# Optimization experiments

Measured on AMD Instinct MI355X. Metric: run time of the kernel, lower is better.

The kernel has to match this reference:

```python
import jax, jax.numpy as jnp
from jax import lax
import numpy as np

D_MODEL = 1024
BATCH = 2
SEQ = 8192
DEPTH = 2
DEC_BATCH = 32
DEC_SEQ = 64
PAST_LEN = 4096

CHUNK = 64
PLE_DIM = 256
D_FF = 4 * D_MODEL
RET_HEADS = 4
RET_DK = 128
RET_DV = 128
DN_HEADS = 4
DN_DK = 128
DN_DV = 128
CONV_W = 4
ROPE_BASE = 10000.0
EPS = 1e-6
RET_W = RET_HEADS * RET_DV
DN_W = DN_HEADS * DN_DV
MIX_W = RET_W + DN_W
DN_CONV_CH = DN_HEADS * (2 * DN_DK + DN_DV)
IN_COLS = 2 * RET_HEADS * RET_DK + RET_W + RET_W + DN_CONV_CH + DN_W + 2 * DN_HEADS


def _rmsnorm(x, g):
    xf = x.astype(jnp.float32)
    y = xf * lax.rsqrt(jnp.mean(xf * xf, axis=-1, keepdims=True) + EPS)
    return (y * g.astype(jnp.float32)).astype(x.dtype)


def _head_layernorm(o, g):
    mu = jnp.mean(o, axis=-1, keepdims=True)
    oc = o - mu
    var = jnp.mean(oc * oc, axis=-1, keepdims=True)
    return oc * lax.rsqrt(var + EPS) * g.astype(jnp.float32).reshape(o.shape[-2:])


def _l2norm(x):
    return x * lax.rsqrt(jnp.sum(x * x, axis=-1, keepdims=True) + EPS)


def _rope(x, pos):
    half = x.shape[-1] // 2
    inv = ROPE_BASE ** (-jnp.arange(half, dtype=jnp.float32) / half)
    ang = pos.astype(jnp.float32)[:, None] * inv[None, :]
    cos = jnp.cos(ang)[None, :, None, :]
    sin = jnp.sin(ang)[None, :, None, :]
    x1, x2 = x[..., :half], x[..., half:]
    return jnp.concatenate([x1 * cos - x2 * sin, x1 * sin + x2 * cos], axis=-1)


def _causal_conv(x, buf, w):
    T = x.shape[1]
    xp = jnp.concatenate([buf.astype(x.dtype), x], axis=1)
    y = xp[:, 0:T] * w[0]
    for i in range(1, CONV_W):
        y = y + xp[:, i:i + T] * w[i]
    return y, xp[:, -(CONV_W - 1):]


def _retention(q, k, v, s0):
    B, T, H, DK = q.shape
    DV = v.shape[-1]
    C = min(CHUNK, T)
    N = T // C
    log_gamma = jnp.log(1.0 - 2.0 ** (-5.0 - jnp.arange(H, dtype=jnp.float32)))
    idx = jnp.arange(C, dtype=jnp.float32)
    intra = jnp.exp(jnp.abs(idx[:, None] - idx[None, :])[None] * log_gamma[:, None, None])
    cross = jnp.exp((idx + 1.0)[None, :] * log_gamma[:, None])
    inject = jnp.exp((C - 1.0 - idx)[None, :] * log_gamma[:, None])
    carry = jnp.exp(C * log_gamma)
    qc = q.reshape(B, N, C, H, DK)
    kc = k.reshape(B, N, C, H, DK)
    vc = v.reshape(B, N, C, H, DV)
    scores = jnp.einsum('bnihd,bnjhd->bnhij', qc, kc) * intra
    o = jnp.einsum('bnhij,bnjhv->bnihv', scores, vc)
    u = jnp.einsum('bnjhd,bnjhv,hj->nbhdv', kc, vc, inject)

    def step(s, u_n):
        return s * carry[:, None, None] + u_n, s

    s_final, s_prev = lax.scan(step, s0, u)
    o = o + jnp.einsum('bnihd,nbhdv,hi->bnihv', qc, s_prev, cross)
    return o.reshape(B, T, H, DV), s_final


def _gated_delta(q, k, v, g, beta, s0):
    B, T, H, DK = q.shape
    DV = v.shape[-1]
    C = min(CHUNK, T)
    N = T // C

    def chunks(x):
        x = x.reshape((B, N, C, H) + x.shape[3:])
        return jnp.moveaxis(x, 3, 2)

    qc, kc, vc = chunks(q), chunks(k), chunks(v)
    gc = jnp.cumsum(chunks(g), axis=-1)
    bc = chunks(beta)
    idx = jnp.arange(C)
    causal = idx[:, None] >= idx[None, :]
    strict = idx[:, None] > idx[None, :]
    decay = jnp.exp(jnp.where(causal, gc[..., :, None] - gc[..., None, :], -jnp.inf))
    kb = kc * bc[..., None]
    a = jnp.where(strict, jnp.einsum('bnhid,bnhjd->bnhij', kb, kc) * decay, 0.0)
    lhs = a + jnp.eye(C, dtype=a.dtype)
    rhs = jnp.concatenate([vc * bc[..., None], kb * jnp.exp(gc)[..., None]], axis=-1)
    sol = lax.linalg.triangular_solve(lhs, rhs, left_side=True, lower=True, unit_diagonal=True)
    u, w = sol[..., :DV], sol[..., DV:]
    attn = jnp.einsum('bnhid,bnhjd->bnhij', qc, kc) * decay
    qg = qc * jnp.exp(gc)[..., None]
    kg = kc * jnp.exp(gc[..., -1:] - gc)[..., None]
    g_end = jnp.exp(gc[..., -1])
    xs = tuple(jnp.moveaxis(t, 1, 0) for t in (u, w, attn, qg, kg, g_end))

    def step(s, inp):
        u_n, w_n, attn_n, qg_n, kg_n, ge_n = inp
        v_new = u_n - jnp.einsum('bhcd,bhdv->bhcv', w_n, s)
        o_n = jnp.einsum('bhcd,bhdv->bhcv', qg_n, s) + jnp.einsum('bhij,bhjv->bhiv', attn_n, v_new)
        s = s * ge_n[..., None, None] + jnp.einsum('bhcd,bhcv->bhdv', kg_n, v_new)
        return s, o_n

    s_final, o = lax.scan(step, s0, xs)
    o = jnp.transpose(o, (1, 0, 3, 2, 4)).reshape(B, T, H, DV)
    return o, s_final


def _layer(h, p, conv_buf, s_ret, s_dn, pos0, norm1_g, w_in, conv_w, dt_bias, a_log, ret_norm_g,
           dn_norm_g, w_out, norm2_g, w_up, w_down, ple_proj, ple_norm_g, ple_gate_w, ple_gate_b):
    B, T, _ = h.shape
    f32 = jnp.float32
    xn = _rmsnorm(h, norm1_g)
    z = xn @ w_in
    sizes = [RET_HEADS * RET_DK, RET_HEADS * RET_DK, RET_W, RET_W, DN_CONV_CH, DN_W, DN_HEADS, DN_HEADS]
    offs = [int(o) for o in np.cumsum(sizes)[:-1]]
    q_a, k_a, v_a, g_a, qkv_b, g_b, b_b, a_b = jnp.split(z, offs, axis=-1)

    pos = pos0 + jnp.arange(T)
    q_a = _rope(q_a.reshape(B, T, RET_HEADS, RET_DK).astype(f32), pos)
    k_a = _rope(k_a.reshape(B, T, RET_HEADS, RET_DK).astype(f32), pos) * (RET_DK ** -0.5)
    v_a = v_a.reshape(B, T, RET_HEADS, RET_DV).astype(f32)
    o_a, s_ret_new = _retention(q_a, k_a, v_a, s_ret.astype(f32))
    o_a = _head_layernorm(o_a, ret_norm_g) * jax.nn.silu(g_a.astype(f32)).reshape(B, T, RET_HEADS, RET_DV)

    c, conv_new = _causal_conv(qkv_b, conv_buf, conv_w)
    c = jax.nn.silu(c.astype(f32))
    q_b, k_b, v_b = jnp.split(c, [DN_HEADS * DN_DK, 2 * DN_HEADS * DN_DK], axis=-1)
    q_b = _l2norm(q_b.reshape(B, T, DN_HEADS, DN_DK)) * (DN_DK ** -0.5)
    k_b = _l2norm(k_b.reshape(B, T, DN_HEADS, DN_DK))
    v_b = v_b.reshape(B, T, DN_HEADS, DN_DV)
    g = -jnp.exp(a_log.astype(f32)) * jax.nn.softplus(a_b.astype(f32) + dt_bias.astype(f32))
    beta = jax.nn.sigmoid(b_b.astype(f32))
    o_b, s_dn_new = _gated_delta(q_b, k_b, v_b, g, beta, s_dn.astype(f32))
    o_b = _rmsnorm(o_b, dn_norm_g) * jax.nn.silu(g_b.astype(f32)).reshape(B, T, DN_HEADS, DN_DV)

    mix = jnp.concatenate([o_a.reshape(B, T, RET_W), o_b.reshape(B, T, DN_W)], axis=-1).astype(h.dtype)
    h = h + mix @ w_out
    up = jax.nn.relu(_rmsnorm(h, norm2_g) @ w_up)
    h = h + (up * up) @ w_down
    gate = jax.nn.sigmoid(_rmsnorm(h, ple_norm_g) @ ple_gate_w + ple_gate_b)
    h = h + (p @ ple_proj) * gate
    return h, s_ret_new.astype(s_ret.dtype), s_dn_new.astype(s_dn.dtype), conv_new


def _trunk(x, p, conv_bufs, s_rets, s_dns, pos0, layer_weights, final_norm_g):
    h = x
    new_ret, new_dn, new_conv = [], [], []
    for l in range(DEPTH):
        lw = [wt[l] for wt in layer_weights]
        h, sr, sd, cb = _layer(h, p[l], conv_bufs[l], s_rets[l], s_dns[l], pos0, *lw)
        new_ret.append(sr)
        new_dn.append(sd)
        new_conv.append(cb)
    y = _rmsnorm(h, final_norm_g)
    return y, jnp.stack(new_ret), jnp.stack(new_dn), jnp.stack(new_conv)


def setup_inputs(seed: int = 0) -> dict:
    key = jax.random.key(seed)
    ks = jax.random.split(key, 24)
    f32 = jnp.float32

    def nrm(k, shape, scale):
        return jax.random.normal(k, shape, f32) * scale

    x_prompt = nrm(ks[0], (BATCH, SEQ, D_MODEL), 1.0)
    x_sample = nrm(ks[1], (DEC_BATCH, DEC_SEQ, D_MODEL), 1.0)
    p_prompt = nrm(ks[2], (DEPTH, BATCH, SEQ, PLE_DIM), 1.0)
    p_sample = nrm(ks[3], (DEPTH, DEC_BATCH, DEC_SEQ, PLE_DIM), 1.0)
    state_ret = nrm(ks[4], (DEPTH, DEC_BATCH, RET_HEADS, RET_DK, RET_DV), 0.1)
    state_delta = nrm(ks[5], (DEPTH, DEC_BATCH, DN_HEADS, DN_DK, DN_DV), 0.1)
    state_conv = nrm(ks[6], (DEPTH, DEC_BATCH, CONV_W - 1, DN_CONV_CH), 1.0)
    norm1_g = 1.0 + nrm(ks[7], (DEPTH, D_MODEL), 0.02)
    w_in = nrm(ks[8], (DEPTH, D_MODEL, IN_COLS), D_MODEL ** -0.5)
    conv_w = nrm(ks[9], (DEPTH, CONV_W, DN_CONV_CH), CONV_W ** -0.5)
    dt = jnp.exp(jax.random.uniform(ks[10], (DEPTH, DN_HEADS), f32, np.log(1e-3), np.log(1e-1)))
    dt_bias = dt + jnp.log(-jnp.expm1(-dt))
    a_log = jnp.log(jax.random.uniform(ks[11], (DEPTH, DN_HEADS), f32, 1.0, 16.0))
    ret_norm_g = 1.0 + nrm(ks[12], (DEPTH, RET_W), 0.02)
    dn_norm_g = 1.0 + nrm(ks[13], (DEPTH, DN_DV), 0.02)
    w_out = nrm(ks[14], (DEPTH, MIX_W, D_MODEL), MIX_W ** -0.5)
    norm2_g = 1.0 + nrm(ks[15], (DEPTH, D_MODEL), 0.02)
    w_up = nrm(ks[16], (DEPTH, D_MODEL, D_FF), D_MODEL ** -0.5)
    w_down = nrm(ks[17], (DEPTH, D_FF, D_MODEL), D_FF ** -0.5)
    ple_proj = nrm(ks[18], (DEPTH, PLE_DIM, D_MODEL), PLE_DIM ** -0.5)
    ple_norm_g = 1.0 + nrm(ks[19], (DEPTH, D_MODEL), 0.02)
    ple_gate_w = nrm(ks[20], (DEPTH, D_MODEL, D_MODEL), D_MODEL ** -0.5)
    ple_gate_b = nrm(ks[21], (DEPTH, D_MODEL), 0.01)
    final_norm_g = 1.0 + nrm(ks[22], (D_MODEL,), 0.02)
    return {'x_prompt': x_prompt, 'x_sample': x_sample, 'p_prompt': p_prompt, 'p_sample': p_sample,
            'state_ret': state_ret, 'state_delta': state_delta, 'state_conv': state_conv,
            'norm1_g': norm1_g, 'w_in': w_in, 'conv_w': conv_w, 'dt_bias': dt_bias, 'a_log': a_log,
            'ret_norm_g': ret_norm_g, 'dn_norm_g': dn_norm_g, 'w_out': w_out, 'norm2_g': norm2_g,
            'w_up': w_up, 'w_down': w_down, 'ple_proj': ple_proj, 'ple_norm_g': ple_norm_g,
            'ple_gate_w': ple_gate_w, 'ple_gate_b': ple_gate_b, 'final_norm_g': final_norm_g}


def reference(x_prompt, x_sample, p_prompt, p_sample, state_ret, state_delta, state_conv,
              norm1_g, w_in, conv_w, dt_bias, a_log, ret_norm_g, dn_norm_g, w_out, norm2_g,
              w_up, w_down, ple_proj, ple_norm_g, ple_gate_w, ple_gate_b, final_norm_g):
    layer_weights = (norm1_g, w_in, conv_w, dt_bias, a_log, ret_norm_g, dn_norm_g, w_out, norm2_g,
                     w_up, w_down, ple_proj, ple_norm_g, ple_gate_w, ple_gate_b)
    bp = x_prompt.shape[0]
    dt_ = x_prompt.dtype
    zero_ret = jnp.zeros((DEPTH, bp, RET_HEADS, RET_DK, RET_DV), dt_)
    zero_dn = jnp.zeros((DEPTH, bp, DN_HEADS, DN_DK, DN_DV), dt_)
    zero_conv = jnp.zeros((DEPTH, bp, CONV_W - 1, DN_CONV_CH), dt_)
    y_prompt, ret_p, dn_p, conv_p = _trunk(x_prompt, p_prompt, zero_conv, zero_ret, zero_dn, 0,
                                           layer_weights, final_norm_g)
    y_sample, ret_s, dn_s, conv_s = _trunk(x_sample, p_sample, state_conv, state_ret, state_delta, PAST_LEN,
                                           layer_weights, final_norm_g)
    return (y_prompt, y_sample, ret_p, dn_p, conv_p, ret_s, dn_s, conv_s)
```

## Files before the change

### kernel.hip

```cpp
#include <hip/hip_runtime.h>
#define ONE_LAUNCH 1
#include <hip/hip_bf16.h>
#include <hip/hip_cooperative_groups.h>
#include <cstdio>
namespace cg = cooperative_groups;

typedef unsigned short u16;
using bf16x8 = __attribute__((ext_vector_type(8))) short;
using bf16x4 = __attribute__((ext_vector_type(4))) short;
using f32x4 = __attribute__((ext_vector_type(4))) float;
using f32x16 = __attribute__((ext_vector_type(16))) float;
#define DEVI __device__ __forceinline__

constexpr int NTOK = 18432, NPR = 16384, DM = 1024, ZC = 4096;
constexpr int NTHR = 256;
constexpr int LDS_BYTES = 73728;
constexpr float EPS = 1e-6f;

constexpr size_t WT_IN = 0, WT_OUT = 4194304, WT_UP = 5242880, WT_DOWN = 9437184, WT_PROJ = 13631488,
                 WT_GATE = 13893632, WT_END = 14942208;
constexpr size_t OFF_WSM = WT_END * 2;
constexpr size_t OFF_XN = OFF_WSM + 65536;
constexpr size_t OFF_Z = OFF_XN + 37748736;
constexpr size_t OFF_UTD = OFF_Z + 150994944;
constexpr size_t OFF_ATT = OFF_UTD + 18874368;
constexpr size_t OFF_ZB = OFF_ATT + 18874368;
constexpr size_t OFF_ZS = OFF_ZB + 2654208;
constexpr size_t OFF_GE = OFF_ZS + 589824;
constexpr size_t OFF_BAR = OFF_GE + 8192;
constexpr size_t OFF_WUP1 = OFF_BAR + 16384 + 32768;
constexpr size_t OFF_TB = OFF_BAR + 16384;
constexpr size_t O_RETP = 18874368, O_DNP = 19136512, O_CONVP = 19398656, O_RETS = 19417088,
                 O_DNS = 23611392, O_CONVS = 27805696;

struct Params {
  const float *x_prompt, *x_sample, *p_prompt, *p_sample, *state_ret, *state_delta, *state_conv;
  const float *norm1_g, *w_in, *conv_w, *dt_bias, *a_log, *ret_norm_g, *dn_norm_g, *w_out, *norm2_g, *w_up,
      *w_down, *ple_proj, *ple_norm_g, *ple_gate_w, *ple_gate_b, *final_norm_g;
  float* out;
  char* ws;
  int phase_lo, phase_hi, coop, pad;
};

extern __shared__ __attribute__((aligned(16))) char smem[];

typedef const __attribute__((address_space(1))) bf16x8* gptr8;
DEVI bf16x8 ldg8(const u16* p) { return *(gptr8)(p); }
DEVI int otid() {
  int t = threadIdx.x;
  asm volatile("" : "+v"(t));
  return t;
}
typedef __bf16 bf2v __attribute__((ext_vector_type(2)));
typedef float f2v __attribute__((ext_vector_type(2)));
typedef unsigned u32x2 __attribute__((ext_vector_type(2)));
DEVI unsigned pk2(float a, float b) {
  f2v v = {a, b};
  bf2v r = __builtin_convertvector(v, bf2v);
  return __builtin_bit_cast(unsigned, r);
}
DEVI u16 f2bf(float f) { return (u16)(pk2(f, 0.f) & 0xffffu); }
DEVI float bf2f(u16 h) { return __uint_as_float(((unsigned)h) << 16); }
DEVI float bfs(short h) { return __uint_as_float(((unsigned)(u16)h) << 16); }
DEVI float wave_sum(float v) {
#pragma unroll
  for (int o = 32; o > 0; o >>= 1) v += __shfl_xor(v, o);
  return v;
}
DEVI float sigmoidf_(float x) { return 1.f / (1.f + __expf(-x)); }
DEVI f32x16 mfma32(bf16x8 a, bf16x8 b, f32x16 c) { return __builtin_amdgcn_mfma_f32_32x32x16_bf16(a, b, c, 0, 0, 0); }
DEVI f32x4 mfma16(bf16x8 a, bf16x8 b, f32x4 c) { return __builtin_amdgcn_mfma_f32_16x16x32_bf16(a, b, c, 0, 0, 0); }
DEVI bf16x4 pack4(float a, float b, float c, float d) {
  u32x2 t = {pk2(a, b), pk2(c, d)};
  return __builtin_bit_cast(bf16x4, t);
}

DEVI void cvt_tile(const float* __restrict__ W, int ldn, int k0, int n0, u16* __restrict__ Wt, int ldk) {
  float* tile = (float*)smem;
  const int tid = otid();
#pragma unroll
  for (int i = 0; i < 4; i++) {
    int kk = (tid >> 4) + 16 * i, n4 = (tid & 15) * 4;
    float4 v = *(const float4*)(W + (size_t)(k0 + kk) * ldn + n0 + n4);
    tile[kk * 65 + n4] = v.x; tile[kk * 65 + n4 + 1] = v.y; tile[kk * 65 + n4 + 2] = v.z; tile[kk * 65 + n4 + 3] = v.w;
  }
  __syncthreads();
  int n = tid >> 2, ks = (tid & 3) * 16;
  bf16x8 o0, o1;
#pragma unroll
  for (int e = 0; e < 8; e++) {
    o0[e] = (short)f2bf(tile[(ks + e) * 65 + n]);
    o1[e] = (short)f2bf(tile[(ks + 8 + e) * 65 + n]);
  }
  u16* dst = Wt + (size_t)(n0 + n) * ldk + k0 + ks;
  *(bf16x8*)dst = o0;
  *(bf16x8*)(dst + 8) = o1;
  __syncthreads();
}

__device__ void convert_weights(const Params& p, int l) {
  u16* WT = (u16*)p.ws;
  const int G = gridDim.x;
  const bool early = (l == 1) && G >= 128;
  for (int t = blockIdx.x; t < 3648; t += G) {
    if (early && (t < 1024 || (t >= 1280 && t < 2304))) continue;
    if (t < 1024) {
      cvt_tile(p.w_in + (size_t)l * 1024 * 4104, 4104, (t >> 6) * 64, (t & 63) * 64, WT + WT_IN, 1024);
    } else if (t < 1280) {
      int u = t - 1024;
      cvt_tile(p.w_out + (size_t)l * 1048576, 1024, (u >> 4) * 64, (u & 15) * 64, WT + WT_OUT, 1024);
    } else if (t < 2304) {
      int u = t - 1280;
      cvt_tile(p.w_up + (size_t)l * 4194304, 4096, (u >> 6) * 64, (u & 63) * 64, WT + WT_UP, 1024);
    } else if (t < 3328) {
      int u = t - 2304;
      cvt_tile(p.w_down + (size_t)l * 4194304, 1024, (u >> 4) * 64, (u & 15) * 64, WT + WT_DOWN, 4096);
    } else if (t < 3392) {
      int u = t - 3328;
      cvt_tile(p.ple_proj + (size_t)l * 262144, 1024, (u >> 4) * 64, (u & 15) * 64, WT + WT_PROJ, 256);
    } else {
      int u = t - 3392;
      cvt_tile(p.ple_gate_w + (size_t)l * 1048576, 1024, (u >> 4) * 64, (u & 15) * 64, WT + WT_GATE, 1024);
    }
  }
  if (l == 0) {
    float2* TB = (float2*)(p.ws + OFF_TB);
    for (int i = blockIdx.x * NTHR + otid(); i < 4096; i += G * NTHR) {
      float inv = exp2f(-(float)(i & 63) * (13.287712379549449f / 64.f));
      float ang = (float)(i >> 6) * inv;
      TB[i] = make_float2(cosf(ang), sinf(ang));
    }
  }
  if (l == 0) {
    float* wsm = (float*)(p.ws + OFF_WSM);
    for (int i = blockIdx.x * NTHR + otid(); i < 16384; i += G * NTHR) {
      int ll = i >> 13, j = (i >> 10) & 7, k = i & 1023;
      wsm[i] = p.w_in[(size_t)ll * 1024 * 4104 + (size_t)k * 4104 + 4096 + j];
    }
  }
}

template <int MODE>
__device__ void norm_phase(const Params& p, int l, const float* __restrict__ gain) {
  const int tid = otid();
  const int lane = tid & 63, w = tid >> 6;
  float* H = p.out;
  u16* XN = (u16*)(p.ws + OFF_XN);
  const float* wsm = (const float*)(p.ws + OFF_WSM) + (size_t)l * 8192;
  float* ZS = (float*)(p.ws + OFF_ZS);
  for (int row = blockIdx.x * 4 + w; row < NTOK; row += gridDim.x * 4) {
    const float* src;
    if (MODE == 0) src = row < NPR ? p.x_prompt + (size_t)row * DM : p.x_sample + (size_t)(row - NPR) * DM;
    else src = H + (size_t)row * DM;
    float4 v[4];
    float ss = 0.f;
#pragma unroll
    for (int i = 0; i < 4; i++) {
      v[i] = *(const float4*)(src + i * 256 + lane * 4);
      ss += v[i].x * v[i].x + v[i].y * v[i].y + v[i].z * v[i].z + v[i].w * v[i].w;
    }
    ss = wave_sum(ss);
    float rstd = rsqrtf(ss * (1.f / 1024.f) + EPS);
    float4 y[4];
#pragma unroll
    for (int i = 0; i < 4; i++) {
      float4 g = *(const float4*)(gain + i * 256 + lane * 4);
      y[i].x = v[i].x * rstd * g.x; y[i].y = v[i].y * rstd * g.y; y[i].z = v[i].z * rstd * g.z; y[i].w = v[i].w * rstd * g.w;
    }
    if (MODE == 4) {
#pragma unroll
      for (int i = 0; i < 4; i++) *(float4*)(H + (size_t)row * DM + i * 256 + lane * 4) = y[i];
    } else {
#pragma unroll
      for (int i = 0; i < 4; i++)
        *(bf16x4*)(XN + (size_t)row * DM + i * 256 + lane * 4) = pack4(y[i].x, y[i].y, y[i].z, y[i].w);
    }
    if (MODE == 0 || MODE == 1) {
      float d[8];
#pragma unroll
      for (int j = 0; j < 8; j++) {
        float a = 0.f;
#pragma unroll
        for (int i = 0; i < 4; i++) {
          float4 wv = *(const float4*)(wsm + j * 1024 + i * 256 + lane * 4);
          a += y[i].x * wv.x + y[i].y * wv.y + y[i].z * wv.z + y[i].w * wv.w;
        }
        d[j] = wave_sum(a);
      }
      if (lane == 0) {
        *(float4*)(ZS + (size_t)row * 8) = make_float4(d[0], d[1], d[2], d[3]);
        *(float4*)(ZS + (size_t)row * 8 + 4) = make_float4(d[4], d[5], d[6], d[7]);
      }
    }
    if (MODE == 3) {
      u16* PB = (u16*)(p.ws + OFF_Z);
      const float* ps = row < NPR ? p.p_prompt + ((size_t)l * NPR + row) * 256
                                  : p.p_sample + ((size_t)l * 2048 + (row - NPR)) * 256;
      float4 pv = *(const float4*)(ps + lane * 4);
      *(bf16x4*)(PB + (size_t)row * 256 + lane * 4) = pack4(pv.x, pv.y, pv.z, pv.w);
    }
  }
}

DEVI int lds_byte(int r, int c) { return r * 128 + ((((c >> 3) ^ (r >> 1)) & 7) << 4) + (c & 7) * 2; }
DEVI void stage_rc(int b, int& R, int& C) {
  R = b >> 7;
  C = ((((b >> 4) ^ (R >> 1)) & 7) << 3);
}

DEVI void gemm_kloop(f32x4 (&acc)[4][4], const u16* __restrict__ A, int lda, const u16* __restrict__ Bt, int ldb,
                     int brow, int bcol, int K, bool pre, const u16* nA, int nlda, const u16* nBt, int nldb, int nbrow,
                     int nbcol) {
  const int tid = otid(), lane = tid & 63, wid = tid >> 6, wr = wid >> 1, wc = wid & 1, fr = lane & 15,
            fq = lane >> 4;
  const int nt = K / 64;
  int sr[4], sc[4];
#pragma unroll
  for (int i = 0; i < 4; i++) stage_rc(tid * 16 + i * 4096, sr[i], sc[i]);
  const u16* Ab = A + (size_t)brow * lda;
  const u16* Bb = Bt + (size_t)bcol * ldb;
#define GSTAGE(buf, kt)                                                                                         \
  do {                                                                                                          \
    _Pragma("unroll") for (int i = 0; i < 4; i++) {                                                             \
      int b_ = tid * 16 + i * 4096;                                                                             \
      __builtin_amdgcn_global_load_lds((const unsigned*)(Ab + (size_t)sr[i] * lda + (kt) * 64 + sc[i]),         \
                                       (unsigned*)(smem + (buf) * 32768 + b_), 16, 0, 0);                       \
      __builtin_amdgcn_global_load_lds((const unsigned*)(Bb + (size_t)sr[i] * ldb + (kt) * 64 + sc[i]),         \
                                       (unsigned*)(smem + (buf) * 32768 + 16384 + b_), 16, 0, 0);               \
    }                                                                                                           \
  } while (0)
#define GSTAGE_NEXT(buf, kt)                                                                                    \
  do {                                                                                                          \
    const u16* nAb_ = nA + (size_t)nbrow * nlda;                                                                \
    const u16* nBb_ = nBt + (size_t)nbcol * nldb;                                                               \
    _Pragma("unroll") for (int i = 0; i < 4; i++) {                                                             \
      int b_ = tid * 16 + i * 4096;                                                                             \
      __builtin_amdgcn_global_load_lds((const unsigned*)(nAb_ + (size_t)sr[i] * nlda + (kt) * 64 + sc[i]),      \
                                       (unsigned*)(smem + (buf) * 32768 + b_), 16, 0, 0);                       \
      __builtin_amdgcn_global_load_lds((const unsigned*)(nBb_ + (size_t)sr[i] * nldb + (kt) * 64 + sc[i]),      \
                                       (unsigned*)(smem + (buf) * 32768 + 16384 + b_), 16, 0, 0);               \
    }                                                                                                           \
  } while (0)
  if (!pre) { GSTAGE(0, 0); GSTAGE(1, 1); }
  for (int t = 0; t < nt; t++) {
    if (t > 0 && (t + 1 < nt || nA)) asm volatile("s_waitcnt vmcnt(8)" ::: "memory");
    else asm volatile("s_waitcnt vmcnt(0)" ::: "memory");
    __builtin_amdgcn_s_barrier();
    asm volatile("" ::: "memory");
    const char* sa = smem + (t & 1) * 32768;
    const char* sb = sa + 16384;
    bf16x8 af[4][2], bf[4][2];
#pragma unroll
    for (int m = 0; m < 4; m++)
#pragma unroll
      for (int k = 0; k < 2; k++) af[m][k] = *(const bf16x8*)(sa + lds_byte(wr * 64 + m * 16 + fr, k * 32 + fq * 8));
#pragma unroll
    for (int n = 0; n < 4; n++)
#pragma unroll
      for (int k = 0; k < 2; k++) bf[n][k] = *(const bf16x8*)(sb + lds_byte(wc * 64 + n * 16 + fr, k * 32 + fq * 8));
    asm volatile("s_waitcnt lgkmcnt(0)" ::: "memory");
    __builtin_amdgcn_s_barrier();
    asm volatile("" ::: "memory");
    if (t + 2 < nt) GSTAGE(t & 1, t + 2);
    else if (nA) GSTAGE_NEXT(t & 1, t + 2 - nt);
#pragma unroll
    for (int k = 0; k < 2; k++)
#pragma unroll
      for (int m = 0; m < 4; m++)
#pragma unroll
        for (int n = 0; n < 4; n++) acc[m][n] = mfma16(bf[n][k], af[m][k], acc[m][n]);
  }
#undef GSTAGE_NEXT
#undef GSTAGE
}

template <int EPI>
__device__ void gemm_phase(const Params& p, int l, const u16* A, int lda, const u16* Bt, int ldb, int N, int K) {
  const int tid = otid(), lane = tid & 63, wid = tid >> 6, wr = wid >> 1, wc = wid & 1, fr = lane & 15,
            fq = lane >> 4;
  const int nN = N / 128, ntile = (NTOK / 128) * nN;
  u16* Z = (u16*)(p.ws + OFF_Z);
  float* H = p.out;
  auto tile_of = [&](int t, int& tm, int& tn) -> bool {
    if (t >= ntile) return false;
    tn = t % nN; tm = t / nN;
    if (gridDim.x == 512) {
      const int k = t >> 9, x = blockIdx.x & 7, j = blockIdx.x >> 3;
      const int nsb = 18 * (nN >> 3), sb = k * 8 + x;
      if (k * 8 + 8 <= nsb) {
        const int tnb = sb % (nN >> 3), tmb = sb / (nN >> 3);
        tm = tmb * 8 + (j >> 3);
        tn = tnb * 8 + (j & 7);
      } else {
        if (j >= 16) return false;
        tm = 128 + x * 2 + (j >> 3);
        tn = j & 7;
      }
    }
    return true;
  };
  const u16* PBp = (const u16*)(p.ws + OFF_Z);
  const u16* WPp = (const u16*)p.ws + WT_PROJ;
  bool pre = false;
  for (int t = blockIdx.x; t < ntile; t += gridDim.x) {
    int tm, tn, ntm = 0, ntn = 0;
    if (!tile_of(t, tm, tn)) break;
    const bool has_next = tile_of(t + gridDim.x, ntm, ntn);
    const int brow = tm * 128, bcol = tn * 128;
    f32x4 acc[4][4];
#pragma unroll
    for (int m = 0; m < 4; m++)
#pragma unroll
      for (int n = 0; n < 4; n++) acc[m][n] = f32x4{0.f, 0.f, 0.f, 0.f};
    if (EPI != 3) {
      gemm_kloop(acc, A, lda, Bt, ldb, brow, bcol, K, pre, has_next ? A : nullptr, lda, Bt, ldb, ntm * 128, ntn * 128);
      pre = has_next;
    }
    if (EPI == 3) {
      u16* PP = (u16*)(p.ws + OFF_UTD);
      gemm_kloop(acc, PBp, 256, WPp, 256, brow, bcol, 256, pre, A, lda, Bt, ldb, brow, bcol);
#pragma unroll
      for (int m = 0; m < 4; m++)
#pragma unroll
        for (int n = 0; n < 4; n++) {
          int row = brow + wr * 64 + m * 16 + fr, col = bcol + wc * 64 + n * 16 + fq * 4;
          *(bf16x4*)(PP + (size_t)row * DM + col) = pack4(acc[m][n][0], acc[m][n][1], acc[m][n][2], acc[m][n][3]);
          acc[m][n] = f32x4{0.f, 0.f, 0.f, 0.f};
        }
      gemm_kloop(acc, A, lda, Bt, ldb, brow, bcol, K, true, has_next ? PBp : nullptr, 256, WPp, 256, ntm * 128, ntn * 128);
      pre = has_next;
#pragma unroll
      for (int m = 0; m < 4; m++)
#pragma unroll
        for (int n = 0; n < 4; n++) {
          int row = brow + wr * 64 + m * 16 + fr, col = bcol + wc * 64 + n * 16 + fq * 4;
          float4 b = *(const float4*)(p.ple_gate_b + (size_t)l * 1024 + col);
          float4* hp = (float4*)(H + (size_t)row * DM + col);
          float4 hv = *hp;
          const bf16x4 pq = *(const bf16x4*)(PP + (size_t)row * DM + col);
          hv.x += bfs(pq[0]) * sigmoidf_(acc[m][n][0] + b.x);
          hv.y += bfs(pq[1]) * sigmoidf_(acc[m][n][1] + b.y);
          hv.z += bfs(pq[2]) * sigmoidf_(acc[m][n][2] + b.z);
          hv.w += bfs(pq[3]) * sigmoidf_(acc[m][n][3] + b.w);
          *hp = hv;
        }
    } else {
#pragma unroll
      for (int m = 0; m < 4; m++)
#pragma unroll
        for (int n = 0; n < 4; n++) {
          int row = brow + wr * 64 + m * 16 + fr, col = bcol + wc * 64 + n * 16 + fq * 4;
          f32x4 a = acc[m][n];
          if (EPI == 0) {
            bf16x4 zb4 = pack4(a[0], a[1], a[2], a[3]);
            *(bf16x4*)(Z + (size_t)row * ZC + col) = zb4;
            int rr = (row & 63) - 61;
            if (rr >= 0 && col >= 2048 && col < 3584) {
              u16* ZB = (u16*)(p.ws + OFF_ZB);
              int ch = col - 2048;
              *(bf16x4*)(ZB + ((size_t)(row >> 6) * 3 + rr) * 1536 + ch) = zb4;
              if (row >= NPR) {
                int b = (row - NPR) >> 6;
                *(float4*)(p.out + O_CONVS + (((size_t)l * 32 + b) * 3 + rr) * 1536 + ch) = make_float4(a[0], a[1], a[2], a[3]);
              } else if ((row & 8191) >= 8189) {
                int b = row >> 13;
                *(float4*)(p.out + O_CONVP + (((size_t)l * 2 + b) * 3 + rr) * 1536 + ch) = make_float4(a[0], a[1], a[2], a[3]);
              }
            }
          } else if (EPI == 1) {
            float4* hp = (float4*)(H + (size_t)row * DM + col);
            const float* rs = (l == 0 && K == 1024)
                                  ? (row < NPR ? p.x_prompt + (size_t)row * DM + col : p.x_sample + (size_t)(row - NPR) * DM + col)
                                  : (const float*)hp;
            float4 hv = *(const float4*)rs;
            hv.x += a[0]; hv.y += a[1]; hv.z += a[2]; hv.w += a[3];
            *hp = hv;
          } else if (EPI == 2) {
            float r0 = fmaxf(a[0], 0.f), r1 = fmaxf(a[1], 0.f), r2 = fmaxf(a[2], 0.f), r3 = fmaxf(a[3], 0.f);
            *(bf16x4*)(Z + (size_t)row * ZC + col) = pack4(r0 * r0, r1 * r1, r2 * r2, r3 * r3);
          }
        }
    }
  }
}


template <int KS>
DEVI int fragA(int row, int k8) { return ((((row >> 5) * KS + (k8 >> 1)) * 2 + (k8 & 1)) * 32 + (row & 31)) * 8; }
DEVI int fragU(int dv, int tok) {
  return ((((dv >> 5) * 2 + (tok >> 5)) * 64 + ((tok >> 2) & 1) * 32 + (dv & 31)) * 16) + ((tok >> 3) & 3) * 4;
}
DEVI size_t slotaddr(int row0, int slot, int L) { return (size_t)(row0 + (L >> 7)) * ZC + slot + (L & 127); }

constexpr int LP = 136;

__device__ void c2_ret(const Params& p, int l, int chunk, int h) {
  u16* Z = (u16*)(p.ws + OFF_Z);
  u16* ATT = (u16*)(p.ws + OFF_ATT);
  int tid_ = threadIdx.x;
  asm volatile("" : "+v"(tid_));
  const int tid = tid_, lane = tid & 63, w = __builtin_amdgcn_readfirstlane(tid >> 6), r = lane & 31, hh = lane >> 5;
  u16* qs = (u16*)smem;
  u16* ks = qs + 64 * LP;
  u16* vs = ks + 64 * LP;
  const int row0 = chunk * 64;
  const bool is_sample = chunk >= 256;
  const int pos0 = is_sample ? 4096 : (chunk & 127) * 64;
  const float lg2 = log2f(1.f - exp2f(-5.f - (float)h));
  const int cq = h * 128, ck = 512 + h * 128, cv = 1024 + h * 128;
  {
    const float2* TB = (const float2*)(p.ws + OFF_TB);
    float2* ab = (float2*)(smem + 52224);
    bf16x8 q1[2], q2[2], k1[2], k2[2], vv[4];
#pragma unroll
    for (int it = 0; it < 2; it++) {
      int item = it * 256 + tid;
      int t = item >> 3, cg8 = (item & 7) * 8;
      size_t zr = (size_t)(row0 + t) * ZC;
      q1[it] = *(const bf16x8*)(Z + zr + cq + cg8); q2[it] = *(const bf16x8*)(Z + zr + cq + 64 + cg8);
      k1[it] = *(const bf16x8*)(Z + zr + ck + cg8); k2[it] = *(const bf16x8*)(Z + zr + ck + 64 + cg8);
    }
#pragma unroll
    for (int it = 0; it < 4; it++) {
      int item = it * 256 + tid;
      vv[it] = *(const bf16x8*)(Z + (size_t)(row0 + (item >> 4)) * ZC + cv + (item & 15) * 8);
    }
    if (tid < 64) {
      float inv = exp2f(-(float)tid * (13.287712379549449f / 64.f));
      float ang = (float)pos0 * inv;
      ab[tid] = make_float2(cosf(ang), sinf(ang));
    }
#pragma unroll
    for (int it = 0; it < 4; it++) {
      int item = it * 256 + tid;
      *(bf16x8*)(vs + (item >> 4) * LP + (item & 15) * 8) = vv[it];
    }
    __syncthreads();
#pragma unroll
    for (int it = 0; it < 2; it++) {
      int item = it * 256 + tid;
      int t = item >> 3, cg8 = (item & 7) * 8;
      bf16x8 sq1, sq2, sk1, sk2;
#pragma unroll
      for (int e = 0; e < 8; e++) {
        int d = cg8 + e;
        float2 B = TB[t * 64 + d], A = ab[d];
        float cs = A.x * B.x - A.y * B.y, sn = A.y * B.x + A.x * B.y;
        float a = bfs(q1[it][e]), b = bfs(q2[it][e]);
        float qa = a * cs - b * sn, qb = a * sn + b * cs;
        sq1[e] = (short)f2bf(qa); sq2[e] = (short)f2bf(qb);
        a = bfs(k1[it][e]); b = bfs(k2[it][e]);
        float ka = (a * cs - b * sn) * 0.08838834764831845f, kb = (a * sn + b * cs) * 0.08838834764831845f;
// ... 154 lines not shown
    float x = ab + p.dt_bias[l * 4 + h];
    float sp = x > 20.f ? x : log1pf(expf(x));
    float gc = -expf(p.a_log[l * 4 + h]) * sp;
#pragma unroll
    for (int o = 1; o < 64; o <<= 1) {
      float v = __shfl_up(gc, o);
      if (lane >= o) gc += v;
    }
    float gl = __shfl(gc, 63);
    gcs[lane] = gc;
    su[lane] = beta;
    sw[lane] = beta * expf(gc);
    egq[lane] = expf(gc);
    egk[lane] = expf(gl - gc);
    if (lane == 63) GE[chunk * 4 + h] = expf(gc);
  }
  __syncthreads();
  {
    const int ib = w & 1, jb = w >> 1;
    const int i = ib * 32 + r;
    u16* att = ATT + (size_t)(1152 + chunk * 4 + h) * 4096;
    if (jb <= ib) {
      f32x16 aK, aQ;
#pragma unroll
      for (int e = 0; e < 16; e++) { aK[e] = 0.f; aQ[e] = 0.f; }
#pragma unroll
      for (int kk = 0; kk < 8; kk++) {
        bf16x8 a = *(const bf16x8*)(ks + (jb * 32 + r) * LP + kk * 16 + hh * 8);
        bf16x8 bk = *(const bf16x8*)(ks + (ib * 32 + r) * LP + kk * 16 + hh * 8);
        bf16x8 bq = *(const bf16x8*)(qs + (ib * 32 + r) * LP + kk * 16 + hh * 8);
        aK = mfma32(a, bk, aK);
        aQ = mfma32(a, bq, aQ);
      }
      const float gi = gcs[i], bi = su[i];
#pragma unroll
      for (int g = 0; g < 4; g++) {
        int j0 = jb * 32 + 8 * g + 4 * hh;
        float oa[4], oq[4];
#pragma unroll
        for (int e = 0; e < 4; e++) {
          int j = j0 + e;
          float dec = (i >= j) ? expf(gi - gcs[j]) : 0.f;
          oa[e] = (i > j) ? aK[4 * g + e] * bi * dec : 0.f;
          oq[e] = aQ[4 * g + e] * dec;
        }
        *(float4*)(Af + i * 64 + j0) = make_float4(oa[0], oa[1], oa[2], oa[3]);
        *(bf16x4*)(att + fragA<4>(i, j0 >> 3) + (j0 & 7)) = pack4(oq[0], oq[1], oq[2], oq[3]);
      }
    } else {
#pragma unroll
      for (int g = 0; g < 4; g++) {
        int j0 = jb * 32 + 8 * g + 4 * hh;
        *(float4*)(Af + i * 64 + j0) = make_float4(0.f, 0.f, 0.f, 0.f);
        *(bf16x4*)(att + fragA<4>(i, j0 >> 3) + (j0 & 7)) = bf16x4{0, 0, 0, 0};
      }
    }
  }
  __syncthreads();
  {
#pragma unroll 1
    for (int it = 0; it < 4; it++) {
      int item = it * 256 + tid;
      int t = item >> 4, c8 = (item & 15) * 8;
      bf16x8 v = *(const bf16x8*)(qs + t * LP + c8);
      float sc = egq[t];
      bf16x8 o;
#pragma unroll
      for (int e = 0; e < 8; e++) o[e] = (short)f2bf(bfs(v[e]) * sc);
      *(bf16x8*)(Z + slotaddr(row0, 2560 + h * 128, fragA<8>(t, c8 >> 3))) = o;
    }
    const int d = tid & 127, half = tid >> 7;
#pragma unroll
    for (int q4 = 0; q4 < 4; q4++) {
      bf16x8 ok;
#pragma unroll
      for (int e = 0; e < 8; e++) {
        int tt = half * 32 + q4 * 8 + e;
        ok[e] = (short)f2bf(bf2f(ks[tt * LP + d]) * egk[tt]);
      }
      *(bf16x8*)(Z + slotaddr(row0, 3072 + h * 128, fragA<4>(d, (half * 32 + q4 * 8) >> 3))) = ok;
    }
  }
  __syncthreads();
  {
    const int cc = tid & 127;
    const u16* src = (tid < 128) ? vs : ks;
    const float* scl = (tid < 128) ? su : sw;
    float x[64];
    int vzero;
    asm volatile("v_mov_b32 %0, 0" : "=v"(vzero));
    const float* Afv = Af + vzero;
    const float* sclv = scl + vzero;
#pragma unroll
    for (int i = 0; i < 64; i++) {
      float acc = bf2f(src[i * LP + cc]) * sclv[i], acc2 = 0.f;
#pragma unroll
      for (int j4 = 0; j4 < (i + 3) / 4; j4++) {
        float4 av = *(const float4*)(Afv + i * 64 + j4 * 4);
        if (j4 * 4 + 0 < i) acc -= av.x * x[j4 * 4 + 0];
        if (j4 * 4 + 1 < i) acc2 -= av.y * x[j4 * 4 + 1];
        if (j4 * 4 + 2 < i) acc -= av.z * x[j4 * 4 + 2];
        if (j4 * 4 + 3 < i) acc2 -= av.w * x[j4 * 4 + 3];
      }
      x[i] = acc + acc2;
      __builtin_amdgcn_sched_barrier(0);
    }
    if (tid < 128) {
      u16* ut = UTD + (size_t)(chunk * 4 + h) * 8192;
#pragma unroll
      for (int q4 = 0; q4 < 16; q4++)
        *(bf16x4*)(ut + fragU(cc, q4 * 4)) = pack4(x[q4 * 4], x[q4 * 4 + 1], x[q4 * 4 + 2], x[q4 * 4 + 3]);
    } else {
#pragma unroll
      for (int i = 0; i < 64; i++) qs[i * LP + cc] = f2bf(x[i]);
    }
  }
  __syncthreads();
#pragma unroll 1
  for (int it = 0; it < 4; it++) {
    int item = it * 256 + tid;
    int t = item >> 4, c8 = (item & 15) * 8;
    *(bf16x8*)(Z + slotaddr(row0, 2048 + h * 128, fragA<8>(t, c8 >> 3))) = *(const bf16x8*)(qs + t * LP + c8);
  }
  __syncthreads();
}

constexpr int STP = 136, VNP = 72, OBP = 40;
__device__ void scan_task(const Params& p, int l, int type, int seq, int h, int s) {
  const u16* Z = (const u16*)(p.ws + OFF_Z);
  const u16* ATT = (const u16*)(p.ws + OFF_ATT);
  const u16* UTD = (const u16*)(p.ws + OFF_UTD);
  const float* GE = (const float*)(p.ws + OFF_GE);
  u16* XN = (u16*)(p.ws + OFF_XN);
  const int tid = otid(), lane = tid & 63, w = __builtin_amdgcn_readfirstlane(tid >> 6), r = lane & 31, hh = lane >> 5;
  u16* ST = (u16*)smem;
  u16* VNT = ST + 32 * STP;
  u16* OB = VNT + 32 * VNP;
  const int nchunks = seq < 2 ? 128 : 1;
  const int chunk0 = seq < 2 ? seq * 128 : 256 + (seq - 2);
  const int dv0 = s * 32;
  const int c0 = type ? 2048 + h * 128 : h * 128;
  const int c1 = c0 + 512, c2 = c0 + 1024;
  const int colA8 = (w < 2) ? c0 : (type ? c1 : c0);
  const int colKT = type ? c2 : c1;
  const int mb = w & 1;
  const float carry = exp2f(64.f * log2f(1.f - exp2f(-5.f - (float)h)));
  f32x16 S;
  if (seq < 2) {
#pragma unroll
    for (int e = 0; e < 16; e++) S[e] = 0.f;
  } else {
    const float* s0 = (type ? p.state_delta : p.state_ret) + (((size_t)l * 32 + (seq - 2)) * 4 + h) * 16384;
#pragma unroll
    for (int e = 0; e < 16; e++) {
      int dk = w * 32 + (e & 3) + 8 * (e >> 2) + 4 * hh;
      S[e] = s0[(size_t)dk * 128 + dv0 + r];
    }
  }
#pragma unroll
  for (int g = 0; g < 4; g++)
    *(bf16x4*)(ST + r * STP + w * 32 + 8 * g + 4 * hh) = pack4(S[4 * g], S[4 * g + 1], S[4 * g + 2], S[4 * g + 3]);

  struct Ops { bf16x8 F8[8]; bf16x8 F4[4]; bf16x8 KT[4]; };
  const bool needA8 = (w >= 2) || type;
  auto load_ops = [&](Ops& o, int chunk) {
    const u16* zb = Z + (size_t)(chunk * 64 + (lane >> 4)) * ZC + (lane & 15) * 8;
    asm volatile("" : "+v"(zb));
    {
      const u16* a8 = zb + (size_t)(mb * 32) * ZC + colA8;
#pragma unroll
      for (int ks = 0; ks < 8; ks++) o.F8[ks] = ldg8(a8 + (size_t)(ks * 4) * ZC);
    }
    {
      const u16* f4p;
      int f4s;
      if (w >= 2) {
        f4p = ATT + (size_t)(type * 1152 + chunk * 4 + h) * 4096 + (mb * 256 + lane) * 8;
        f4s = 512;
      } else {
        const int L_ = ((s * 2 + mb) * 64 + lane) * 16;
        f4p = type ? UTD + (size_t)(chunk * 4 + h) * 8192 + L_ : Z + slotaddr(chunk * 64, c2, L_);
        f4s = 8;
      }
#pragma unroll
      for (int ks = 0; ks < 4; ks++) o.F4[ks] = ldg8(f4p + ((w >= 2) ? ks : (ks & 1)) * f4s);
    }
    {
      const u16* kt = zb + (size_t)(w * 16) * ZC + colKT;
#pragma unroll
      for (int ks = 0; ks < 4; ks++) o.KT[ks] = ldg8(kt + (size_t)(ks * 4) * ZC);
    }
  };
#define LBAR() do { asm volatile("s_waitcnt lgkmcnt(0)" ::: "memory"); __builtin_amdgcn_s_barrier(); asm volatile("" ::: "memory"); } while (0)
  auto step = [&](const Ops& o, int chunk, float ge) {
    f32x16 acc;
#pragma unroll
    for (int e = 0; e < 16; e++) acc[e] = 0.f;
    if (needA8) {
      f32x16 acc2;
#pragma unroll
      for (int e = 0; e < 16; e++) acc2[e] = 0.f;
      bf16x8 sb[8];
#pragma unroll
      for (int ks = 0; ks < 8; ks++) sb[ks] = *(const bf16x8*)(ST + r * STP + ks * 16 + hh * 8);
#pragma unroll
      for (int ks = 0; ks < 8; ks += 2) {
        acc = mfma32(o.F8[ks], sb[ks], acc);
        acc2 = mfma32(o.F8[ks + 1], sb[ks + 1], acc2);
      }
#pragma unroll
      for (int e = 0; e < 16; e++) acc[e] += acc2[e];
    }
    if (w < 2) {
#pragma unroll
      for (int g = 0; g < 4; g++) {
        const bf16x8 uu = o.F4[g >> 1];
        const int ub = (g & 1) * 4;
        float v0 = bfs(uu[ub]) - acc[4 * g], v1 = bfs(uu[ub + 1]) - acc[4 * g + 1], v2 = bfs(uu[ub + 2]) - acc[4 * g + 2],
              v3 = bfs(uu[ub + 3]) - acc[4 * g + 3];
        *(bf16x4*)(VNT + r * VNP + mb * 32 + 8 * g + 4 * hh) = pack4(v0, v1, v2, v3);
      }
    }
    LBAR();
    bf16x8 vb[4];
#pragma unroll
    for (int ks = 0; ks < 4; ks++) vb[ks] = *(const bf16x8*)(VNT + r * VNP + ks * 16 + hh * 8);
#pragma unroll
    for (int e = 0; e < 16; e++) S[e] *= ge;
#pragma unroll
    for (int ks = 0; ks < 4; ks++) S = mfma32(o.KT[ks], vb[ks], S);
#pragma unroll
    for (int g = 0; g < 4; g++)
      *(bf16x4*)(ST + r * STP + w * 32 + 8 * g + 4 * hh) = pack4(S[4 * g], S[4 * g + 1], S[4 * g + 2], S[4 * g + 3]);
    if (w >= 2) {
#pragma unroll
      for (int ks = 0; ks < 4; ks++) acc = mfma32(o.F4[ks], vb[ks], acc);
      u16* op = XN + (size_t)(chunk * 64 + mb * 32) * DM + type * 512 + h * 128 + dv0 + r;
#pragma unroll
      for (int e = 0; e < 16; e++) {
        const int tok = (e & 3) + 8 * (e >> 2) + 4 * hh;
        const unsigned val = f2bf(acc[e]);
        asm volatile("global_store_short %0, %1, off" ::"v"(op + (size_t)tok * DM), "v"(val) : "memory");
      }
    }
    LBAR();
  };
  float gev0 = carry, gev1 = carry;
  if (type) {
    gev0 = (lane < nchunks) ? GE[(chunk0 + lane) * 4 + h] : 1.f;
    gev1 = (64 + lane < nchunks) ? GE[(chunk0 + 64 + lane) * 4 + h] : 1.f;
  }
  auto flush = [&](int cbase, int nst) {
    for (int it = tid; it < nst * 256; it += 256) {
      int st = it >> 8, tok = (it >> 2) & 63, pc = it & 3;
      bf16x8 v = *(const bf16x8*)(OB + (((cbase + st) & 7) * 64 + tok) * OBP + pc * 8);
      *(bf16x8*)(XN + (size_t)((cbase + st) * 64 + tok) * DM + type * 512 + h * 128 + dv0 + pc * 8) = v;
    }
    __builtin_amdgcn_s_waitcnt(0x0F70);
  };
  Ops A, B;
  load_ops(A, chunk0);
  __syncthreads();
#define GEV(n_) __uint_as_float(__builtin_amdgcn_readlane(__float_as_uint((n_) < 64 ? gev0 : gev1), (n_) & 63))
  int n = 0;
#pragma unroll 1
  for (; n + 2 < nchunks; n += 2) {
    load_ops(B, chunk0 + n + 1);
    step(A, chunk0 + n, GEV(n));
    load_ops(A, chunk0 + n + 2);
    step(B, chunk0 + n + 1, GEV(n + 1));
  }
  if (n + 1 < nchunks) {
    load_ops(B, chunk0 + n + 1);
    step(A, chunk0 + n, GEV(n));
    step(B, chunk0 + n + 1, GEV(n + 1));
  } else {
    step(A, chunk0 + n, GEV(n));
  }
#undef GEV
#undef LBAR
  float* so;
  if (seq < 2) so = p.out + (type ? O_DNP : O_RETP) + (((size_t)l * 2 + seq) * 4 + h) * 16384;
  else so = p.out + (type ? O_DNS : O_RETS) + (((size_t)l * 32 + (seq - 2)) * 4 + h) * 16384;
#pragma unroll
  for (int e = 0; e < 16; e++) {
    int dk = w * 32 + (e & 3) + 8 * (e >> 2) + 4 * hh;
    so[(size_t)dk * 128 + dv0 + r] = S[e];
  }
  __syncthreads();
}

__device__ void scan_phase(const Params& p, int l) {
  const int G = gridDim.x, b = blockIdx.x;
  if (G >= 128) {
    if (b < 64) {
      int type = (b < 32) ? 1 : 0;
      int bh = b & 7, s = (b >> 3) & 3;
      scan_task(p, l, type, bh >> 2, bh & 3, s);
    } else {
      for (int u = b - 64; u < 1024; u += G - 64) {
        int type = u & 1, s = (u >> 1) & 3, h = (u >> 3) & 3, bb = u >> 5;
        scan_task(p, l, type, 2 + bb, h, s);
      }
      if (l == 0) {
        u16* WT = (u16*)p.ws;
        for (int t = b - 64; t < 2048; t += G - 64) {
          if (t < 1024) {
            cvt_tile(p.w_in + (size_t)1024 * 4104, 4104, (t >> 6) * 64, (t & 63) * 64, WT + WT_IN, 1024);
          } else {
            int u = t - 1024;
            cvt_tile(p.w_up + (size_t)4194304, 4096, (u >> 6) * 64, (u & 63) * 64, (u16*)(p.ws + OFF_WUP1), 1024);
          }
        }
      }
    }
  } else {
    for (int t = b; t < 1088; t += G) {
      if (t < 64) {
        int type = (t < 32) ? 1 : 0;
        int bh = t & 7, s = (t >> 3) & 3;
        scan_task(p, l, type, bh >> 2, bh & 3, s);
      } else {
        int u = t - 64;
        int type = u & 1, s = (u >> 1) & 3, h = (u >> 3) & 3, bb = u >> 5;
        scan_task(p, l, type, 2 + bb, h, s);
      }
    }
  }
}

__device__ void fin_phase(const Params& p, int l) {
  const int tid = otid();
  const int lane = tid & 63, w = tid >> 6;
  u16* XN = (u16*)(p.ws + OFF_XN);
  const u16* Z = (const u16*)(p.ws + OFF_Z);
  for (int row = blockIdx.x * 4 + w; row < NTOK; row += gridDim.x * 4) {
    u16* op = XN + (size_t)row * DM + lane * 16;
    bf16x8 o0 = *(const bf16x8*)op, o1 = *(const bf16x8*)(op + 8);
    float v[16];
#pragma unroll
    for (int e = 0; e < 8; e++) { v[e] = bfs(o0[e]); v[8 + e] = bfs(o1[e]); }
    const bool ret = lane < 32;
    float s1 = 0.f, s2 = 0.f;
#pragma unroll
    for (int e = 0; e < 16; e++) { s1 += v[e]; s2 += v[e] * v[e]; }
    s1 += __shfl_xor(s1, 1); s1 += __shfl_xor(s1, 2); s1 += __shfl_xor(s1, 4);
    s2 += __shfl_xor(s2, 1); s2 += __shfl_xor(s2, 2); s2 += __shfl_xor(s2, 4);
    float mu = ret ? s1 * (1.f / 128.f) : 0.f;
    float var = s2 * (1.f / 128.f) - mu * mu;
    var = fmaxf(var, 0.f);
    float rstd = rsqrtf(var + EPS);
    const int col = lane * 16;
    const u16* gp = Z + (size_t)row * ZC + (ret ? 1536 + col : 3584 + (col - 512));
    bf16x8 g0 = *(const bf16x8*)gp, g1 = *(const bf16x8*)(gp + 8);
    const float* ng = ret ? p.ret_norm_g + (size_t)l * 512 + col : p.dn_norm_g + (size_t)l * 128 + (col & 127);
    bf16x8 r0, r1;
#pragma unroll
    for (int e = 0; e < 16; e++) {
      float gt = bfs(e < 8 ? g0[e & 7] : g1[e & 7]);
      float y = (v[e] - mu) * rstd * ng[e] * (gt * sigmoidf_(gt));
      if (e < 8) r0[e & 7] = (short)f2bf(y); else r1[e & 7] = (short)f2bf(y);
    }
    *(bf16x8*)op = r0;
    *(bf16x8*)(op + 8) = r1;
  }
}


#define XB_TMO      128
#define XB_XCNT(j)  (256  + 64 * (j))
#define XB_XSUB(j)  (1280 + 64 * (j))
#define XB_XGEN(j)  (2304 + 64 * (j))
#define XB_TOP      3328
#define XB_TOPGEN   3392
#define XCD_BAR_WORDS 3456
#define XB_SPIN_CAP (1u << 22)
#define LAS __attribute__((address_space(3)))
DEVI unsigned xb_ld(unsigned* p) { return __hip_atomic_load(p, __ATOMIC_RELAXED, __HIP_MEMORY_SCOPE_AGENT); }
DEVI unsigned xb_add(unsigned* p, unsigned v) { return __hip_atomic_fetch_add(p, v, __ATOMIC_RELAXED, __HIP_MEMORY_SCOPE_AGENT); }
DEVI unsigned xb_xcc_id() { return (unsigned)__builtin_amdgcn_s_getreg((3 << 11) | 20) & 0xFu; }
#define XB_SPIN(cond, bar) do { unsigned _sp = 0; while (cond) { __builtin_amdgcn_s_sleep(1); \
    if ((++_sp & 255u) == 0u) { if (xb_ld(&(bar)[XB_TMO])) break; if (_sp > XB_SPIN_CAP) { atomicAdd(&(bar)[XB_TMO], 1u); break; } } } } while (0)
struct XcdBarrier { unsigned* bar; unsigned x; volatile LAS unsigned* st; };
DEVI XcdBarrier xcd_barrier_post(unsigned* bar, volatile LAS unsigned* st) {
  XcdBarrier b; b.bar = bar; b.x = xb_xcc_id(); b.st = st;
  if (threadIdx.x == 0) (void)xb_add(&bar[XB_XCNT(b.x)], 1u);
  return b;
}
DEVI void xcd_barrier_complete(unsigned* bar, unsigned x, unsigned& nloc, unsigned& nx) {
  const unsigned G = gridDim.x * gridDim.y * gridDim.z;
  unsigned sum, cnt, mine, sp = 0u;
  for (;;) {
    sum = 0u; cnt = 0u; mine = 0u;
#pragma unroll
    for (unsigned j = 0; j < 16; ++j) { const unsigned c = xb_ld(&bar[XB_XCNT(j)]); sum += c; cnt += (c > 0u) ? 1u : 0u; mine = (j == x) ? c : mine; }
    if (sum == G) break;
    __builtin_amdgcn_s_sleep(1);
    if ((++sp & 255u) == 0u) { if (xb_ld(&bar[XB_TMO])) break; if (sp > XB_SPIN_CAP) { atomicAdd(&bar[XB_TMO], 1u); break; } }
  }
  nloc = mine > 0u ? mine : 1u; nx = cnt > 0u ? cnt : 1u;
}
DEVI void xcd_barrier(const XcdBarrier& b) {
  asm volatile("s_waitcnt vmcnt(0)" ::: "memory");
  __syncthreads();
  if (threadIdx.x == 0) {
    unsigned* bar = b.bar;
    __builtin_amdgcn_s_waitcnt(0);
    unsigned nloc = b.st[0], nx = b.st[1];
    if (nloc == 0u) { xcd_barrier_complete(bar, b.x, nloc, nx); b.st[0] = nloc; b.st[1] = nx; }
    const unsigned old = xb_add(&bar[XB_XSUB(b.x)], 1u);
    const unsigned gen = old / nloc;
    if (old + 1u == (gen + 1u) * nloc) {
      __builtin_amdgcn_fence(__ATOMIC_RELEASE, "agent");
      asm volatile("s_waitcnt vmcnt(0)" ::: "memory");
      const unsigned og = xb_add(&bar[XB_TOP], 1u);
      const unsigned tg = og / nx;
      if (og + 1u == (tg + 1u) * nx) xb_add(&bar[XB_TOPGEN], 1u);
      else XB_SPIN(xb_ld(&bar[XB_TOPGEN]) == tg, bar);
      __builtin_amdgcn_fence(__ATOMIC_ACQUIRE, "agent");
      xb_add(&bar[XB_XGEN(b.x)], 1u);
      asm volatile("s_waitcnt vmcnt(0)" ::: "memory");
    } else {
      XB_SPIN(xb_ld(&bar[XB_XGEN(b.x)]) == gen, bar);
      __builtin_amdgcn_fence(__ATOMIC_ACQUIRE, "agent");
      asm volatile("s_waitcnt vmcnt(0)" ::: "memory");
    }
  }
  __syncthreads();
}

__global__ void __launch_bounds__(NTHR, 2) fwd_kernel(Params p) {
  const u16* WT = (const u16*)p.ws;
  const u16* XN = (const u16*)(p.ws + OFF_XN);
  const u16* Zc = (const u16*)(p.ws + OFF_Z);
  XcdBarrier xb;
  if (p.coop == 1) {
    volatile LAS unsigned* st = (volatile LAS unsigned*)(smem + LDS_BYTES - 16);
    if (threadIdx.x == 0) { st[0] = 0u; st[1] = 0u; }
    __syncthreads();
    xb = xcd_barrier_post((unsigned*)(p.ws + OFF_BAR), st);
  }
  for (int ph = p.phase_lo; ph < p.phase_hi; ph++) {
    if (ph == 0) {
      convert_weights(p, 0);
    } else if (ph == 23) {
      norm_phase<4>(p, 0, p.final_norm_g);
    } else {
      const int l = (ph - 1) / 11, sub = (ph - 1) % 11;
      switch (sub) {
        case 0:
          if (l == 0) norm_phase<0>(p, l, p.norm1_g);
          else { convert_weights(p, l); norm_phase<1>(p, l, p.norm1_g + (size_t)l * 1024); }
          break;
        case 1: gemm_phase<0>(p, l, XN, 1024, WT + WT_IN, 1024, 4096, 1024); break;
        case 2:
          for (int t = blockIdx.x; t < 2304; t += gridDim.x) {
            int type, idx;
            if (t < 2048) { type = (t >> 9) & 1; idx = (t >> 10) * 512 + (t & 511); }
            else { type = t & 1; idx = 1024 + ((t - 2048) >> 1); }
            const int h = idx & 3, chunk = idx >> 2;
            if (type) c2_delta(p, l, chunk, h); else c2_ret(p, l, chunk, h);
          }
          break;
        case 3: scan_phase(p, l); break;
        case 4: fin_phase(p, l); break;
        case 5: gemm_phase<1>(p, l, XN, 1024, WT + WT_OUT, 1024, 1024, 1024); break;
        case 6: norm_phase<2>(p, l, p.norm2_g + (size_t)l * 1024); break;
        case 7: gemm_phase<2>(p, l, XN, 1024, (l == 1 && gridDim.x >= 128) ? (const u16*)(p.ws + OFF_WUP1) : WT + WT_UP, 1024, 4096, 1024); break;
        case 8: gemm_phase<1>(p, l, Zc, 4096, WT + WT_DOWN, 4096, 1024, 4096); break;
        case 9: norm_phase<3>(p, l, p.ple_norm_g + (size_t)l * 1024); break;
        case 10: gemm_phase<3>(p, l, XN, 1024, WT + WT_GATE, 1024, 1024, 1024); break;
      }
    }
    if (ph + 1 < p.phase_hi) {
      if (p.coop == 1) xcd_barrier(xb);
      else if (p.coop == 2) cg::this_grid().sync();
    }
  }
}

extern "C" void kernel_launch(void* const* d_in, const int* in_sizes, int n_in, void* d_out, int out_size, void* d_ws,
                              size_t ws_size, hipStream_t stream) {
  static int grid_blocks = 0;
  if (!grid_blocks) {
    int dev = 0, cus = 0, per_cu = 0;
    hipGetDevice(&dev);
    hipDeviceGetAttribute(&cus, hipDeviceAttributeMultiprocessorCount, dev);
    hipFuncSetAttribute((const void*)fwd_kernel, hipFuncAttributeMaxDynamicSharedMemorySize, LDS_BYTES);
    hipOccupancyMaxActiveBlocksPerMultiprocessor(&per_cu, fwd_kernel, NTHR, LDS_BYTES);
    if (per_cu < 1) per_cu = 1;
    if (per_cu > 2) per_cu = 2;
    grid_blocks = cus * per_cu;
  }
  Params p{};
  const float** f = (const float**)&p;
  for (int i = 0; i < 23; i++) f[i] = (const float*)d_in[i];
  p.out = (float*)d_out;
  p.ws = (char*)d_ws;
  p.pad = 0;
#ifndef ONE_LAUNCH
  p.coop = 0;
  for (int ph = 0; ph < 24; ph++) {
    p.phase_lo = ph;
    p.phase_hi = ph + 1;
    hipLaunchKernelGGL(fwd_kernel, dim3(grid_blocks), dim3(NTHR), LDS_BYTES, stream, p);
  }
#else
  p.coop = 1;
  hipMemsetAsync((char*)d_ws + OFF_BAR, 0, XCD_BAR_WORDS * 4, stream);
  p.phase_lo = 0;
  p.phase_hi = 24;
  void* args[] = {&p};
  hipError_t e = hipLaunchCooperativeKernel((void*)fwd_kernel, dim3(grid_blocks), dim3(NTHR), args, LDS_BYTES, stream);
  if (e != hipSuccess) fprintf(stderr, "cooperative launch failed: %s (grid %d)\n", hipGetErrorString(e), grid_blocks);
#endif
}
```

Measured before the change: 2.499 ms.

## Drop early layer-1 weight conversion and stage decay-gate weights in LDS

Removes the overlap of layer-1 w_in/w_up bf16 conversion with the layer-0 scan phase, so all layer-1 weights are again converted at the start of layer 1. The separate ph==0 conversion phase is merged into the first norm phase, which removes one grid barrier. The 8 extra w_in columns used in the norm phase are now gathered from global memory into LDS per block, instead of being precomputed into a workspace buffer. This trades scan-phase overlap and a cheaper per-row load for one fewer barrier and less workspace traffic, but it serialises the layer-1 conversion and has every block redo a strided gather.

New measurement: 2.401 ms. 3.9% less time.

```diff
diff --git a/kernel.hip b/kernel.hip
--- a/kernel.hip
+++ b/kernel.hip
@@ -28,7 +28,6 @@
 constexpr size_t OFF_ZS = OFF_ZB + 2654208;
 constexpr size_t OFF_GE = OFF_ZS + 589824;
 constexpr size_t OFF_BAR = OFF_GE + 8192;
-constexpr size_t OFF_WUP1 = OFF_BAR + 16384 + 32768;
 constexpr size_t OFF_TB = OFF_BAR + 16384;
 constexpr size_t O_RETP = 18874368, O_DNP = 19136512, O_CONVP = 19398656, O_RETS = 19417088,
                  O_DNS = 23611392, O_CONVS = 27805696;
@@ -101,9 +100,7 @@
 __device__ void convert_weights(const Params& p, int l) {
   u16* WT = (u16*)p.ws;
   const int G = gridDim.x;
-  const bool early = (l == 1) && G >= 128;
   for (int t = blockIdx.x; t < 3648; t += G) {
-    if (early && (t < 1024 || (t >= 1280 && t < 2304))) continue;
     if (t < 1024) {
       cvt_tile(p.w_in + (size_t)l * 1024 * 4104, 4104, (t >> 6) * 64, (t & 63) * 64, WT + WT_IN, 1024);
     } else if (t < 1280) {
@@ -131,13 +128,6 @@
       TB[i] = make_float2(cosf(ang), sinf(ang));
     }
   }
-  if (l == 0) {
-    float* wsm = (float*)(p.ws + OFF_WSM);
-    for (int i = blockIdx.x * NTHR + otid(); i < 16384; i += G * NTHR) {
-      int ll = i >> 13, j = (i >> 10) & 7, k = i & 1023;
-      wsm[i] = p.w_in[(size_t)ll * 1024 * 4104 + (size_t)k * 4104 + 4096 + j];
-    }
-  }
 }
 
 template <int MODE>
@@ -146,8 +136,18 @@
   const int lane = tid & 63, w = tid >> 6;
   float* H = p.out;
   u16* XN = (u16*)(p.ws + OFF_XN);
-  const float* wsm = (const float*)(p.ws + OFF_WSM) + (size_t)l * 8192;
   float* ZS = (float*)(p.ws + OFF_ZS);
+  const float* wsm = (const float*)(smem + 20480);
+  if (MODE == 0 || MODE == 1) {
+    float* wl = (float*)(smem + 20480);
+    const float* wsrc = p.w_in + (size_t)l * 1024 * 4104 + 4096;
+#pragma unroll 4
+    for (int it = 0; it < 32; it++) {
+      const int idx = it * 256 + tid, k = idx >> 3, j = idx & 7;
+      wl[j * 1024 + k] = wsrc[(size_t)k * 4104 + j];
+    }
+    __syncthreads();
+  }
   for (int row = blockIdx.x * 4 + w; row < NTOK; row += gridDim.x * 4) {
     const float* src;
     if (MODE == 0) src = row < NPR ? p.x_prompt + (size_t)row * DM : p.x_sample + (size_t)(row - NPR) * DM;
@@ -908,17 +908,6 @@
         int type = u & 1, s = (u >> 1) & 3, h = (u >> 3) & 3, bb = u >> 5;
         scan_task(p, l, type, 2 + bb, h, s);
       }
-      if (l == 0) {
-        u16* WT = (u16*)p.ws;
-        for (int t = b - 64; t < 2048; t += G - 64) {
-          if (t < 1024) {
-            cvt_tile(p.w_in + (size_t)1024 * 4104, 4104, (t >> 6) * 64, (t & 63) * 64, WT + WT_IN, 1024);
-          } else {
-            int u = t - 1024;
-            cvt_tile(p.w_up + (size_t)4194304, 4096, (u >> 6) * 64, (u & 63) * 64, (u16*)(p.ws + OFF_WUP1), 1024);
-          }
-        }
-      }
     }
   } else {
     for (int t = b; t < 1088; t += G) {
@@ -1047,15 +1036,14 @@
     xb = xcd_barrier_post((unsigned*)(p.ws + OFF_BAR), st);
   }
   for (int ph = p.phase_lo; ph < p.phase_hi; ph++) {
-    if (ph == 0) {
-      convert_weights(p, 0);
-    } else if (ph == 23) {
+    if (ph == 0) continue;
+    if (ph == 23) {
       norm_phase<4>(p, 0, p.final_norm_g);
     } else {
       const int l = (ph - 1) / 11, sub = (ph - 1) % 11;
       switch (sub) {
         case 0:
-          if (l == 0) norm_phase<0>(p, l, p.norm1_g);
+          if (l == 0) { convert_weights(p, 0); norm_phase<0>(p, l, p.norm1_g); }
           else { convert_weights(p, l); norm_phase<1>(p, l, p.norm1_g + (size_t)l * 1024); }
           break;
         case 1: gemm_phase<0>(p, l, XN, 1024, WT + WT_IN, 1024, 4096, 1024); break;
@@ -1072,7 +1060,7 @@
         case 4: fin_phase(p, l); break;
         case 5: gemm_phase<1>(p, l, XN, 1024, WT + WT_OUT, 1024, 1024, 1024); break;
         case 6: norm_phase<2>(p, l, p.norm2_g + (size_t)l * 1024); break;
-        case 7: gemm_phase<2>(p, l, XN, 1024, (l == 1 && gridDim.x >= 128) ? (const u16*)(p.ws + OFF_WUP1) : WT + WT_UP, 1024, 4096, 1024); break;
+        case 7: gemm_phase<2>(p, l, XN, 1024, WT + WT_UP, 1024, 4096, 1024); break;
         case 8: gemm_phase<1>(p, l, Zc, 4096, WT + WT_DOWN, 4096, 1024, 4096); break;
         case 9: norm_phase<3>(p, l, p.ple_norm_g + (size_t)l * 1024); break;
         case 10: gemm_phase<3>(p, l, XN, 1024, WT + WT_GATE, 1024, 1024, 1024); break;
```
